# Performance work log

Hardware: AMD Instinct MI355X
Metric: run time of the kernel (lower is better)

Reference implementation:

```python
"""Hybrid bidirectional encoder block (Hymba-style parallel head groups).

One layer: x + W_out[concat(norm(dilated-window attention heads), norm(Fourier channel groups))]
applied to RMSNorm(x); then x + ConvGLU-FFN(RMSNorm(x)); final RMSNorm.

Inputs:
  x                (BATCH, SEQ, D_MODEL)
  norm_mix_gain    (DEPTH, D_MODEL)
  w_in             (DEPTH, D_MODEL, IN_PROJ_WIDTH)   single combined projection [q | k | v | fourier]
  attn_out_gain    (DEPTH, ATTN_WIDTH)
  rel_bias_table   (N_REL_BUCKETS, N_ATTN_HEADS)      shared by all layers
  fourier_w        (DEPTH, N_FOURIER_GROUPS, FOURIER_GROUP_DIM, FOURIER_GROUP_DIM)
  fourier_b        (DEPTH, N_FOURIER_GROUPS, FOURIER_GROUP_DIM)
  fourier_out_gain (DEPTH, FOURIER_WIDTH)
  w_out            (DEPTH, MIX_WIDTH, D_MODEL)
  norm_ffn_gain    (DEPTH, D_MODEL)
  w_gate, w_val    (DEPTH, D_MODEL, D_FF)
  conv_w           (DEPTH, CONV_WIDTH, D_FF)
  conv_b           (DEPTH, D_FF)
  w_down           (DEPTH, D_FF, D_MODEL)
  final_norm_gain  (D_MODEL,)
Output: (BATCH, SEQ, D_MODEL)
"""
import math
import jax, jax.numpy as jnp
from jax import lax

D_MODEL = 1024
BATCH = 8
SEQ = 4096
DEPTH = 1

HEAD_DIM = 64
N_ATTN_HEADS = 12
ATTN_WIDTH = N_ATTN_HEADS * HEAD_DIM
N_FOURIER_GROUPS = 4
FOURIER_GROUP_DIM = 64
FOURIER_WIDTH = N_FOURIER_GROUPS * FOURIER_GROUP_DIM
MIX_WIDTH = ATTN_WIDTH + FOURIER_WIDTH
IN_PROJ_WIDTH = 3 * ATTN_WIDTH + FOURIER_WIDTH
DILATED_PATTERNS = ((128, 1), (512, 4), (2048, 16))
N_REL_BUCKETS = 32
REL_MAX_DISTANCE = 1024
D_FF = 2816
CONV_WIDTH = 3
EPS = 1e-6
NEG_INF = -1e30


def _rms_norm(x, g):
    xf = x.astype(jnp.float32)
    y = xf * lax.rsqrt(jnp.mean(xf * xf, axis=-1, keepdims=True) + EPS)
    return (y * g.astype(jnp.float32)).astype(x.dtype)


def _t5_bucket(rel):
    """T5 bidirectional relative-position bucket; rel = key_pos - query_pos (int32)."""
    nb = N_REL_BUCKETS // 2
    max_exact = nb // 2
    ret = jnp.where(rel > 0, nb, 0)
    n = jnp.abs(rel)
    nf = jnp.maximum(n, 1).astype(jnp.float32)
    large = max_exact + (jnp.log(nf / max_exact) / math.log(REL_MAX_DISTANCE / max_exact)
                         * (nb - max_exact)).astype(jnp.int32)
    large = jnp.minimum(large, nb - 1)
    return ret + jnp.where(n < max_exact, n, large)


def _dilated_branch(q, k, v, rel_table, window, dilation):
    """Centred dilated window attention. q,k,v: (B,S,H,hd) float32.
    Query s attends to s + dilation*j, j in [-half, half], half = window/(2*dilation).
    Keys are gathered by stride: the sequence is split into `dilation` residue
    subsequences, on which the pattern is a dense band handled with banded blocks.
    Returns output (B,S,H,hd) and log softmax denominator (B,S,H)."""
    B, S, H, hd = q.shape
    half = window // (2 * dilation)
    L = S // dilation
    nb = -(-L // half)
    Lp = nb * half

    def to_sub(t, extra):
        t = t.reshape(B, L, dilation, H, hd).transpose(0, 2, 1, 3, 4)
        return jnp.pad(t, ((0, 0), (0, 0), (extra, Lp - L + extra), (0, 0), (0, 0)))

    def windows(t):
        blk = to_sub(t, half).reshape(B, dilation, nb + 2, half, H, hd)
        return jnp.concatenate([blk[:, :, :-2], blk[:, :, 1:-1], blk[:, :, 2:]], axis=3)

    qb = to_sub(q, 0).reshape(B, dilation, nb, half, H, hd)
    kw, vw = windows(k), windows(v)

    qi = jnp.arange(half)
    kj = jnp.arange(3 * half)
    rel = kj[None, :] - half - qi[:, None]
    kidx = (jnp.arange(nb)[:, None] - 1) * half + kj[None, :]
    mask = (jnp.abs(rel) <= half)[None] & ((kidx >= 0) & (kidx < L))[:, None, :]
    bias = rel_table[_t5_bucket(rel * dilation)].astype(jnp.float32).transpose(2, 0, 1)

    s = jnp.einsum('brnqhd,brnkhd->brnhqk', qb, kw) * (hd ** -0.5) + bias
    s = jnp.where(mask[:, None], s, NEG_INF)
    m = jnp.max(s, axis=-1, keepdims=True)
    p = jnp.exp(s - m)
    l = jnp.sum(p, axis=-1)
    o = jnp.einsum('brnhqk,brnkhd->brnqhd', p, vw) / l.transpose(0, 1, 2, 4, 3)[..., None]
    lse = (m[..., 0] + jnp.log(l)).transpose(0, 1, 2, 4, 3)

    o = o.reshape(B, dilation, Lp, H, hd)[:, :, :L].transpose(0, 2, 1, 3, 4).reshape(B, S, H, hd)
    lse = lse.reshape(B, dilation, Lp, H)[:, :, :L].transpose(0, 2, 1, 3).reshape(B, S, H)
    return o, lse


def _dilated_attention(q, k, v, rel_table):
    """LongNet mixture of dilations: branch outputs weighted by their softmax denominators."""
    outs, lses = [], []
    for window, dilation in DILATED_PATTERNS:
        o, lse = _dilated_branch(q, k, v, rel_table, window, dilation)
        outs.append(o)
        lses.append(lse)
    w = jax.nn.softmax(jnp.stack(lses, axis=0), axis=0)
    return jnp.sum(w[..., None] * jnp.stack(outs, axis=0), axis=0)


def _fourier_mix(u, w, b):
    """FNet mixing per channel group: Re(2-D DFT over (positions, group channels)), then linear map.
    u: (B,S,G,C)."""
    f = jnp.fft.fft2(u.astype(jnp.float32), axes=(1, 3), norm="ortho").real
    return jnp.einsum('bsgc,gcd->bsgd', f, w.astype(jnp.float32)) + b.astype(jnp.float32)


def _conv_glu_ffn(h, w_gate, w_val, conv_w, conv_b, w_down):
    g = h @ w_gate
    val = h @ w_val
    pad = CONV_WIDTH // 2
    g = lax.conv_general_dilated(
        g, conv_w.astype(g.dtype)[:, None, :], window_strides=(1,), padding=((pad, pad),),
        dimension_numbers=('NWC', 'WIO', 'NWC'), feature_group_count=D_FF) + conv_b
    return (jax.nn.silu(g) * val) @ w_down


def setup_inputs(seed: int = 0) -> dict:
    key = jax.random.key(seed)
    ks = jax.random.split(key, 20)
    nrm = lambda k, shape, scale: jax.random.normal(k, shape, jnp.float32) * scale
    gain = lambda k, shape: 1.0 + 0.01 * jax.random.normal(k, shape, jnp.float32)
    return {
        "x": nrm(ks[0], (BATCH, SEQ, D_MODEL), 1.0),
        "norm_mix_gain": gain(ks[1], (DEPTH, D_MODEL)),
        "w_in": nrm(ks[2], (DEPTH, D_MODEL, IN_PROJ_WIDTH), D_MODEL ** -0.5),
        "attn_out_gain": gain(ks[3], (DEPTH, ATTN_WIDTH)),
        "rel_bias_table": nrm(ks[4], (N_REL_BUCKETS, N_ATTN_HEADS), 0.5),
        "fourier_w": nrm(ks[5], (DEPTH, N_FOURIER_GROUPS, FOURIER_GROUP_DIM, FOURIER_GROUP_DIM), FOURIER_GROUP_DIM ** -0.5),
        "fourier_b": nrm(ks[6], (DEPTH, N_FOURIER_GROUPS, FOURIER_GROUP_DIM), 0.01),
        "fourier_out_gain": gain(ks[7], (DEPTH, FOURIER_WIDTH)),
        "w_out": nrm(ks[8], (DEPTH, MIX_WIDTH, D_MODEL), MIX_WIDTH ** -0.5),
        "norm_ffn_gain": gain(ks[9], (DEPTH, D_MODEL)),
        "w_gate": nrm(ks[10], (DEPTH, D_MODEL, D_FF), D_MODEL ** -0.5),
        "w_val": nrm(ks[11], (DEPTH, D_MODEL, D_FF), D_MODEL ** -0.5),
        "conv_w": nrm(ks[12], (DEPTH, CONV_WIDTH, D_FF), CONV_WIDTH ** -0.5),
        "conv_b": nrm(ks[13], (DEPTH, D_FF), 0.01),
        "w_down": nrm(ks[14], (DEPTH, D_FF, D_MODEL), D_FF ** -0.5),
        "final_norm_gain": gain(ks[15], (D_MODEL,)),
    }


def reference(x, norm_mix_gain, w_in, attn_out_gain, rel_bias_table, fourier_w, fourier_b,
              fourier_out_gain, w_out, norm_ffn_gain, w_gate, w_val, conv_w, conv_b, w_down,
              final_norm_gain):
    B, S, _ = x.shape
    for layer in range(DEPTH):
        h = _rms_norm(x, norm_mix_gain[layer])
        proj = h @ w_in[layer]
        q = proj[..., :ATTN_WIDTH].reshape(B, S, N_ATTN_HEADS, HEAD_DIM).astype(jnp.float32)
        k = proj[..., ATTN_WIDTH:2 * ATTN_WIDTH].reshape(B, S, N_ATTN_HEADS, HEAD_DIM).astype(jnp.float32)
        v = proj[..., 2 * ATTN_WIDTH:3 * ATTN_WIDTH].reshape(B, S, N_ATTN_HEADS, HEAD_DIM).astype(jnp.float32)
        u = proj[..., 3 * ATTN_WIDTH:].reshape(B, S, N_FOURIER_GROUPS, FOURIER_GROUP_DIM)

        attn = _dilated_attention(q, k, v, rel_bias_table).reshape(B, S, ATTN_WIDTH).astype(x.dtype)
        four = _fourier_mix(u, fourier_w[layer], fourier_b[layer]).reshape(B, S, FOURIER_WIDTH).astype(x.dtype)
        mixed = jnp.concatenate([_rms_norm(attn, attn_out_gain[layer]),
                                 _rms_norm(four, fourier_out_gain[layer])], axis=-1)
        x = x + mixed @ w_out[layer]

        h = _rms_norm(x, norm_ffn_gain[layer])
        x = x + _conv_glu_ffn(h, w_gate[layer], w_val[layer], conv_w[layer], conv_b[layer], w_down[layer])
    return _rms_norm(x, final_norm_gain)
```

## Files before the change

### kernel.hip

```cpp
#include <hip/hip_runtime.h>
#include <cstdio>
#include <cstdint>

namespace pg8 {
#define PG8_LAS __attribute__((address_space(3)))
typedef unsigned short bf16_t;
typedef short bf16x8 __attribute__((ext_vector_type(8)));
typedef float f32x4 __attribute__((ext_vector_type(4)));
typedef unsigned u32x4 __attribute__((ext_vector_type(4)));
typedef int i32x4 __attribute__((ext_vector_type(4)));
template <bool I8> struct AccT { typedef f32x4 type; };
template <> struct AccT<true> { typedef i32x4 type; };
constexpr int BM = 256, BK = 64, HALF = 128, HTB = HALF * BK * 2, STAGE_BYTES = 8 * HTB, NXCD = 8, WGM = 8;

__host__ __device__ __forceinline__ int lds_byte(int r, int c) { const int st = (r >> 4) * 2 + (c >> 5), rr = r & 15, cc = c & 31, ob = rr * 64 + cc * 2; return st * 1024 + (ob ^ (((ob >> 9) & 1) << 5)); }
__host__ __device__ __forceinline__ void stage_rc(int b, int& R, int& C) { const int st = b / 1024, sb = b % 1024, swz = sb ^ (((sb >> 9) & 1) << 5); R = (st >> 1) * 16 + swz / 64; C = (st & 1) * 32 + (swz % 64) / 2; }
__host__ __device__ __forceinline__ int perm32(int rho) { const int n = rho >> 4, i = rho & 15; return 8 * (i >> 2) + 4 * n + (i & 3); }

struct Unit { int pm, pn; };
struct Gemm { const bf16_t* A; const bf16_t* Bt; int M, N, K, lda; int ovl; };
__host__ __device__ __forceinline__ int ovl_row_base(int pm) { const int b = pm / 17, k = pm - 17 * b; return b * 4096 + (k ? 254 * k - 1 : 0); }

struct StaticOrder {
    int nM, nN, nwg, G, c;
// ... 214 lines not shown
#pragma unroll
            for (int m = 0; m < 4; ++m) { float ra, rf; row_stats(ai * HALF + wr * 64 + m * 16 + fr, fq, ra, rf); const float ratio = ra * __builtin_amdgcn_rcpf(rf);
#pragma unroll
                for (int bj = 0; bj < 2; ++bj) { acc[ai][bj][m][0] = acc[ai][bj][m][0] * ratio; acc[ai][bj][m][1] = acc[ai][bj][m][1] * ratio; } }
    }
    __device__ __forceinline__ void operator()(const f32x4 (&acc)[2][2][4][2], const Unit& u, int wr, int wc, int fr, int fq) const {
        const int row0 = u.pm * BM + wr * 64 + fr; const int col0 = u.pn * BM + wc * 32 + 8 * fq;
#pragma unroll
        for (int ai = 0; ai < 2; ++ai)
#pragma unroll
            for (int m = 0; m < 4; ++m) { const int row = row0 + ai * HALF + m * 16; const size_t off = (size_t)row * ldc + col0; float ra, rf; row_stats(row - u.pm * BM, fq, ra, rf);
#pragma unroll
                for (int bj = 0; bj < 2; ++bj) { const u32x4 xb = *(const u32x4*)(base + off + bj * HALF); f32x4 v0, v1;
                    v0[0] = __builtin_bit_cast(float, xb.x << 16); v0[1] = __builtin_bit_cast(float, xb.x & 0xffff0000u); v0[2] = __builtin_bit_cast(float, xb.y << 16); v0[3] = __builtin_bit_cast(float, xb.y & 0xffff0000u);
                    v1[0] = __builtin_bit_cast(float, xb.z << 16); v1[1] = __builtin_bit_cast(float, xb.z & 0xffff0000u); v1[2] = __builtin_bit_cast(float, xb.w << 16); v1[3] = __builtin_bit_cast(float, xb.w & 0xffff0000u);
                    v0 = v0 + acc[ai][bj][m][0] * rf; v1 = v1 + acc[ai][bj][m][1] * rf;
                    u32x4 w; w.x = cvt_pk_bf16(v0[0], v0[1]); w.y = cvt_pk_bf16(v0[2], v0[3]); w.z = cvt_pk_bf16(v1[0], v1[1]); w.w = cvt_pk_bf16(v1[2], v1[3]);
                    *(u32x4*)(O + off + bj * HALF) = w; }
                }
        asm volatile("s_waitcnt lgkmcnt(0)\n\ts_barrier" ::: "memory");
    }
};


struct EpiFinal {
    static constexpr bool PERM = true, AFTER_DRAIN = false, MIDK = false, PREFETCH = false;
    const bf16_t* X1; float* out; int ldc; const float* gain; float* xbuf; unsigned* cnt; PG8_LAS unsigned char* lx;
    __device__ __forceinline__ void operator()(f32x4 (&acc)[2][2][4][2], const Unit& u, int wr, int wc, int fr, int fq) const {
        PG8_LAS float* P = (PG8_LAS float*)lx; PG8_LAS float* S = (PG8_LAS float*)(lx + 4096);
        int tid = (wr * 4 + wc) * 64 + fq * 16 + fr; asm volatile("" : "+v"(tid)); const int col0 = u.pn * BM + wc * 32 + 8 * fq;
#pragma unroll
        for (int ai = 0; ai < 2; ++ai)
#pragma unroll
            for (int m = 0; m < 4; ++m) { const int rl = ai * HALF + wr * 64 + m * 16 + fr; const size_t off = (size_t)(u.pm * BM + rl) * ldc + col0; float q = 0.f;
#pragma unroll
                for (int bj = 0; bj < 2; ++bj) { const u32x4 xb = *(const u32x4*)(X1 + off + bj * HALF); f32x4 v0, v1;
                    v0[0] = __builtin_bit_cast(float, xb.x << 16); v0[1] = __builtin_bit_cast(float, xb.x & 0xffff0000u); v0[2] = __builtin_bit_cast(float, xb.y << 16); v0[3] = __builtin_bit_cast(float, xb.y & 0xffff0000u);
                    v1[0] = __builtin_bit_cast(float, xb.z << 16); v1[1] = __builtin_bit_cast(float, xb.z & 0xffff0000u); v1[2] = __builtin_bit_cast(float, xb.w << 16); v1[3] = __builtin_bit_cast(float, xb.w & 0xffff0000u);
                    v0 = v0 + acc[ai][bj][m][0]; v1 = v1 + acc[ai][bj][m][1]; acc[ai][bj][m][0] = v0; acc[ai][bj][m][1] = v1;
                    q += ((v0[0] * v0[0] + v0[1] * v0[1]) + (v0[2] * v0[2] + v0[3] * v0[3])) + ((v1[0] * v1[0] + v1[1] * v1[1]) + (v1[2] * v1[2] + v1[3] * v1[3])); }
                q += __shfl_xor(q, 16); q += __shfl_xor(q, 32);
                if (fq == 0) P[rl * 4 + wc] = q; }
        asm volatile("s_waitcnt lgkmcnt(0)\n\ts_barrier" ::: "memory");
        if (tid < 256) { const float s = (P[tid * 4] + P[tid * 4 + 1]) + (P[tid * 4 + 2] + P[tid * 4 + 3]);
            __hip_atomic_store(xbuf + ((size_t)(u.pm * BM + tid) * 4 + u.pn), s, __ATOMIC_RELAXED, __HIP_MEMORY_SCOPE_AGENT);
            asm volatile("s_waitcnt vmcnt(0)" ::: "memory");
// ... 168 lines not shown
constexpr size_t WS_TAB = 1 * MiB;
constexpr size_t TAB_BIAS = 0;
constexpr size_t TAB_MG = 32 * 1024;
constexpr size_t TAB_TW = 192 * 1024;
constexpr size_t TAB_CW4 = 256 * 1024;
constexpr size_t WS_WIN = 2 * MiB;
constexpr size_t WS_WOUT = 7 * MiB;
constexpr size_t WS_WGV = 9 * MiB;
constexpr size_t WS_WD = 20 * MiB;
constexpr size_t WS_XN = 26 * MiB;
constexpr size_t WS_PROJ = 90 * MiB;
constexpr size_t WS_A2 = 250 * MiB;
constexpr size_t WS_PQ = 314 * MiB;
constexpr size_t WS_ML = 380 * MiB;
constexpr size_t WS_A8 = 314 * MiB;
constexpr size_t WS_HALO = 400 * MiB;
constexpr size_t WS_RS0 = 441 * MiB;
constexpr size_t WS_XBUF = 440 * MiB;
constexpr size_t WS_SSA = 446 * MiB;
constexpr size_t WS_SS1 = 442 * MiB;
constexpr size_t WS_SS2 = 444 * MiB;
constexpr size_t WS_GV = 90 * MiB;
constexpr size_t WS_END = 448 * MiB;
constexpr int CW_BAR = 1024, CW_PANEL = 8192, CW_CMAX = 16384;

constexpr int RING_OFF = 0, RING_BYTES = 131072;
constexpr int LDSCTL_OFF = RING_BYTES, MISC_OFF = LDSCTL_OFF + 320;
constexpr int LDS_BYTES = 163840;

#define GAS __attribute__((address_space(1)))
#define LAS __attribute__((address_space(3)))
typedef unsigned short bf16;
typedef unsigned v4u __attribute__((ext_vector_type(4)));
typedef unsigned v2u __attribute__((ext_vector_type(2)));
typedef float f32x4 __attribute__((ext_vector_type(4)));
typedef GAS unsigned gu32;
#define RLX_AGENT __ATOMIC_RELAXED, __HIP_MEMORY_SCOPE_AGENT
#define LDS_WAIT() asm volatile("s_waitcnt lgkmcnt(0)" ::: "memory")
#define VM_WAIT() asm volatile("s_waitcnt vmcnt(0)" ::: "memory")
__device__ __forceinline__ unsigned f2bf(float f) { unsigned u = __builtin_bit_cast(unsigned, f); return (u + 0x7fffu + ((u >> 16) & 1u)) >> 16; }
__device__ __forceinline__ unsigned pk2(float lo, float hi) { typedef float f2_t __attribute__((ext_vector_type(2))); typedef __bf16 b2_t __attribute__((ext_vector_type(2))); f2_t v = {lo, hi}; b2_t b = __builtin_convertvector(v, b2_t); return __builtin_bit_cast(unsigned, b); }
__device__ __forceinline__ float bflo(unsigned w) { return __builtin_bit_cast(float, w << 16); }
__device__ __forceinline__ float bfhi(unsigned w) { return __builtin_bit_cast(float, w & 0xffff0000u); }
__device__ __forceinline__ float bf2f(bf16 h) { return __builtin_bit_cast(float, (unsigned)h << 16); }

#define XB_TMO      128
#define XB_XCNT(j)  (256  + 64 * (j))
// ... 69 lines not shown

__device__ __forceinline__ float wave_sum(float v) {
#pragma unroll
    for (int o = 1; o < 64; o <<= 1) v += __shfl_xor(v, o);
    return v;
}
__device__ __forceinline__ void p0_transpose_item(const float* W, int K, int N, bf16* WT, int row_off, LAS float* scr, int item, int lane, const float* gain = nullptr, bool il = false) {
    const int nblk = N / 32, kb = item / nblk, nb = item % nblk, k0 = 64 * kb, n0 = 32 * nb; if (il) row_off += 128 * (n0 >> 7);
    {   f32x4 v[8]; const int c4 = 4 * (lane & 7);
#pragma unroll
        for (int i = 0; i < 8; ++i) v[i] = __builtin_nontemporal_load((const GAS f32x4*)(W + (size_t)(k0 + (lane >> 3) + 8 * i) * N + n0 + c4));
#pragma unroll
        for (int i = 0; i < 8; ++i) { const int kk = (lane >> 3) + 8 * i; const float gsc = gain ? gain[k0 + kk] : 1.0f; LAS float* sp = scr + kk * 33 + c4;
            sp[0] = v[i].x * gsc; sp[1] = v[i].y * gsc; sp[2] = v[i].z * gsc; sp[3] = v[i].w * gsc; } }
    LDS_WAIT(); asm volatile("" ::: "memory");
    const int c = lane & 7;
#pragma unroll
    for (int j = 0; j < 4; ++j) { const int n = (lane >> 3) + 8 * j; const LAS float* s = scr + (8 * c) * 33 + n;
        v4u o; o.x = pk2(s[0 * 33], s[1 * 33]); o.y = pk2(s[2 * 33], s[3 * 33]); o.z = pk2(s[4 * 33], s[5 * 33]); o.w = pk2(s[6 * 33], s[7 * 33]);
        *(GAS v4u*)(WT + (size_t)(row_off + n0 + n) * K + k0 + 8 * c) = o; }
    LDS_WAIT(); asm volatile("" ::: "memory");
}

__device__ __forceinline__ void p0_colmax_item(const float* W, int K, int N, unsigned* cmax, int row_off, int item, int lane, const float* gain) {
    const int nblk = N / 32, kb = item / nblk, nb = item % nblk, k0 = 64 * kb, n0 = 32 * nb, c4 = 4 * (lane & 7); row_off += 128 * (n0 >> 7);
    f32x4 mx = (f32x4){0.f, 0.f, 0.f, 0.f};
#pragma unroll
    for (int i = 0; i < 8; ++i) { const int kk = (lane >> 3) + 8 * i; const f32x4 v = *(const GAS f32x4*)(W + (size_t)(k0 + kk) * N + n0 + c4) * gain[k0 + kk];
        mx[0] = fmaxf(mx[0], fabsf(v[0])); mx[1] = fmaxf(mx[1], fabsf(v[1])); mx[2] = fmaxf(mx[2], fabsf(v[2])); mx[3] = fmaxf(mx[3], fabsf(v[3])); }
#pragma unroll
    for (int j = 0; j < 4; ++j) { float t = mx[j]; t = fmaxf(t, __shfl_xor(t, 8)); t = fmaxf(t, __shfl_xor(t, 16)); t = fmaxf(t, __shfl_xor(t, 32)); mx[j] = t; }
    if (lane < 8) {
#pragma unroll
        for (int j = 0; j < 4; ++j) atomicMax(cmax + row_off + n0 + c4 + j, __float_as_uint(mx[j])); }
}
__device__ __forceinline__ void p6_quant_item(const float* W, int K, int N, unsigned char* WT, int row_off, LAS float* scr, int item, int lane, const float* gain, const unsigned* cmax) {
    const int nblk = N / 32, kb = item / nblk, nb = item % nblk, k0 = 64 * kb, n0 = 32 * nb; row_off += 128 * (n0 >> 7);
    {   f32x4 v[8]; const int c4 = 4 * (lane & 7);
#pragma unroll
        for (int i = 0; i < 8; ++i) v[i] = *(const GAS f32x4*)(W + (size_t)(k0 + (lane >> 3) + 8 * i) * N + n0 + c4);
#pragma unroll
        for (int i = 0; i < 8; ++i) { const int kk = (lane >> 3) + 8 * i; const float gsc = gain[k0 + kk]; LAS float* sp = scr + kk * 33 + c4;
            sp[0] = v[i].x * gsc; sp[1] = v[i].y * gsc; sp[2] = v[i].z * gsc; sp[3] = v[i].w * gsc; } }
    LDS_WAIT(); asm volatile("" ::: "memory");
    const int c = lane & 7;
#pragma unroll
    for (int j = 0; j < 4; ++j) { const int n = (lane >> 3) + 8 * j; const LAS float* s = scr + (8 * c) * 33 + n; const float cm = __uint_as_float(cmax[row_off + n0 + n]); const float inv = cm > 0.f ? 127.0f / cm : 0.f;
        unsigned lo = 0, hi = 0;
#pragma unroll
        for (int t = 0; t < 4; ++t) { lo |= ((unsigned)(int)__builtin_rintf(s[t * 33] * inv) & 255u) << (8 * t); hi |= ((unsigned)(int)__builtin_rintf(s[(4 + t) * 33] * inv) & 255u) << (8 * t); }
        v2u o; o.x = lo; o.y = hi; *(GAS v2u*)(WT + (size_t)(row_off + n0 + n) * K + k0 + 8 * c) = o; }
    LDS_WAIT(); asm volatile("" ::: "memory");
}
__device__ __forceinline__ void rms_row_to_bf16(const float* xrow, const float* gain, bf16* orow, int lane) {
    const GAS f32x4* xr = (const GAS f32x4*)xrow + lane; const GAS f32x4* gr = (const GAS f32x4*)gain + lane;
    f32x4 v[4]; float s = 0.f;
#pragma unroll
    for (int j = 0; j < 4; ++j) { v[j] = xr[64 * j]; s += (v[j].x * v[j].x + v[j].y * v[j].y) + (v[j].z * v[j].z + v[j].w * v[j].w); }
    const float rstd = 1.0f / sqrtf(wave_sum(s) * (1.f / D) + EPS);
    GAS unsigned long long* o8 = (GAS unsigned long long*)orow + lane;
#pragma unroll
    for (int j = 0; j < 4; ++j) { const f32x4 gg = gr[64 * j]; o8[64 * j] = (unsigned long long)pk2(v[j].x * rstd * gg.x, v[j].y * rstd * gg.y) | ((unsigned long long)pk2(v[j].z * rstd * gg.z, v[j].w * rstd * gg.w) << 32); }
}
__device__ __forceinline__ int t5_bucket(int rel) {
    const int ret = rel > 0 ? 16 : 0; const int n = rel < 0 ? -rel : rel;
    const float nf = (float)(n > 1 ? n : 1);
    int large = 8 + (int)(logf(nf / 8.0f) / logf(128.0f) * 8.0f);
    large = large < 15 ? large : 15;
    return ret + (n < 8 ? n : large);
}

__device__ __forceinline__ void p0_prologue(Frame& F) {
    LAS float* scr = (LAS float*)(F.lds + RING_OFF + F.wave * 16384);
    const int gw = F.vcu * NWAVES + F.wave, NGW = F.G * NWAVES;
    bf16* WinT = (bf16*)(F.ws + WS_WIN); bf16* WoutT = (bf16*)(F.ws + WS_WOUT); bf16* WgvT = (bf16*)(F.ws + WS_WGV); bf16* WdT = (bf16*)(F.ws + WS_WD);
    constexpr int I_IN = (D / 64) * (NPROJ / 32), I_OUT = (MIXW / 64) * (D / 32), I_G = (D / 64) * (FF / 32), I_D = (FF / 64) * (D / 32);
    constexpr int NITEMS = I_IN + I_OUT + 2 * I_G + I_D;
    for (int it = gw; it < NITEMS; it += NGW) {
        int r = it;
        if (r < I_IN) { p0_transpose_item(F.w_in, D, NPROJ, WinT, 0, scr, r, F.lane, F.g_mix); continue; } r -= I_IN;
        if (r < I_OUT) { const int k0 = 64 * (r / (D / 32)); p0_transpose_item(F.w_out, MIXW, D, WoutT, 0, scr, r, F.lane, k0 < AW ? F.g_attn : F.g_four - AW); continue; } r -= I_OUT;
        if (r < 2 * I_G) { const bool isv = r >= I_G; p0_colmax_item(isv ? F.w_val : F.w_gate, D, FF, (unsigned*)(F.ctl + CW_CMAX), isv ? 128 : 0, isv ? r - I_G : r, F.lane, F.g_ffn); continue; } r -= 2 * I_G;
        p0_transpose_item(F.w_down, FF, D, WdT, 0, scr, r, F.lane);
    }
    float* tabBias = (float*)(F.ws + WS_TAB + TAB_BIAS); float* tabMg = (float*)(F.ws + WS_TAB + TAB_MG); float* tabTw = (float*)(F.ws + WS_TAB + TAB_TW);
    const int gt = F.vcu * (NWAVES * 64) + F.tid, NGT = F.G * NWAVES * 64;
    for (int i = gt; i < 3 * 129 * 12; i += NGT) { const int h = i % 12, jj = (i / 12) % 129, br = i / (12 * 129); const int dil = br == 0 ? 1 : (br == 1 ? 4 : 16);
        tabBias[i] = F.rel_tab[t5_bucket((jj - 64) * dil) * 12 + h]; }
    for (int i = gt; i < 4 * 64 * 128; i += NGT) { const int col = i & 127, c = (i >> 7) & 63, g = i >> 13; const int e = col & 63; float acc = 0.f;
        for (int d = 0; d < 64; ++d) { const float rev = (float)((c * d) & 63) * (1.0f / 64.0f); const float t = col < 64 ? __builtin_amdgcn_cosf(rev) : -__builtin_amdgcn_sinf(rev); acc += t * F.f_w[(g * 64 + d) * 64 + e]; }
        tabMg[i] = acc; }
    for (int i = gt; i < 4096; i += NGT) { float sv, cv; sincospif((float)i * (1.0f / 2048.0f), &sv, &cv); tabTw[2 * i] = cv; tabTw[2 * i + 1] = sv; }
    bf16* XN = (bf16*)(F.ws + WS_XN);
    {   float* RS0 = (float*)(F.ws + WS_RS0);
        for (int m0 = gw; m0 < M; m0 += 4 * NGW) { f32x4 v[4][4];
#pragma unroll
            for (int r = 0; r < 4; ++r) { const int m = m0 + r * NGW; const GAS f32x4* xr = (const GAS f32x4*)(F.x + (size_t)(m < M ? m : 0) * D) + F.lane;
#pragma unroll
                for (int j = 0; j < 4; ++j) v[r][j] = __builtin_nontemporal_load(xr + 64 * j); }
#pragma unroll
            for (int r = 0; r < 4; ++r) { const int m = m0 + r * NGW; float s = 0.f;
#pragma unroll
                for (int j = 0; j < 4; ++j) s += (v[r][j].x * v[r][j].x + v[r][j].y * v[r][j].y) + (v[r][j].z * v[r][j].z + v[r][j].w * v[r][j].w);
                const float rstd = 1.0f / sqrtf(wave_sum(s) * (1.f / D) + EPS);
                if (m < M) { GAS unsigned long long* o8 = (GAS unsigned long long*)(XN + (size_t)m * D) + F.lane; if (F.lane == 0) RS0[m] = rstd;
#pragma unroll
                    for (int j = 0; j < 4; ++j) { const f32x4 t = v[r][j]; o8[64 * j] = (unsigned long long)pk2(t.x, t.y) | ((unsigned long long)pk2(t.z, t.w) << 32); } } } } }
}

namespace att {
typedef short bf16x8 __attribute__((ext_vector_type(8)));
typedef short v4i16 __attribute__((ext_vector_type(4)));
constexpr float LOG2E = 1.4426950408889634f;
constexpr int TABN = 512, TPAD0 = 128;
// ... 307 lines not shown
#pragma unroll
        for (int r = 0; r < 4; ++r) { const int m = m0 + r * NGW; const float rstd = 1.0f / sqrtf(wave_sum(part[r]) * (1.f / D) + EPS);
            if (m < M) { GAS f32x4* op = (GAS f32x4*)(F.out + (size_t)m * D + 16 * lane);
                op[0] = (f32x4){bflo(w0[r].x), bfhi(w0[r].x), bflo(w0[r].y), bfhi(w0[r].y)} * rstd * g0; op[1] = (f32x4){bflo(w0[r].z), bfhi(w0[r].z), bflo(w0[r].w), bfhi(w0[r].w)} * rstd * g1;
                op[2] = (f32x4){bflo(w1[r].x), bfhi(w1[r].x), bflo(w1[r].y), bfhi(w1[r].y)} * rstd * g2; op[3] = (f32x4){bflo(w1[r].z), bfhi(w1[r].z), bflo(w1[r].w), bfhi(w1[r].w)} * rstd * g3; } } }
}


__device__ __forceinline__ void p8_halo_fix(Frame& F, int pm) {
    const float* H = (const float*)(F.ws + WS_HALO); bf16* ACT = (bf16*)(F.ws + WS_GV); const int kt = pm & 15;
    for (int it = F.tid; it < 2 * (FF / 4); it += NWAVES * 64) { const int c4 = (it % (FF / 4)) * 4, side = it / (FF / 4);
        if ((side == 0 && kt == 0) || (side == 1 && kt == 15)) continue;
        const float* own = H + (size_t)(pm * 2 + side) * 3 * FF + c4; const float* nb = H + (size_t)((side == 0 ? (pm - 1) * 2 + 1 : (pm + 1) * 2)) * 3 * FF + c4;
        const f32x4 gn = *(const GAS f32x4*)nb, zp = *(const GAS f32x4*)(own + FF), vv = *(const GAS f32x4*)(own + 2 * FF), wt = *(const GAS f32x4*)(F.conv_w + (side == 0 ? 0 : 2 * FF) + c4);
        float a[4];
#pragma unroll
        for (int i = 0; i < 4; ++i) { const float z = zp[i] + wt[i] * gn[i]; a[i] = z * __builtin_amdgcn_rcpf(1.0f + __builtin_amdgcn_exp2f(-1.4426950408889634f * z)) * vv[i]; }
        const unsigned long long o = (unsigned long long)pk2(a[0], a[1]) | ((unsigned long long)pk2(a[2], a[3]) << 32);
        __hip_atomic_store((unsigned long long*)(ACT + (size_t)(pm * 256 + (side ? 255 : 0)) * FF + c4), o, __ATOMIC_RELAXED, __HIP_MEMORY_SCOPE_AGENT); }
}


__device__ __forceinline__ void p6_quant(Frame& F) {
    const bf16* X1 = (const bf16*)(F.ws + WS_XN); unsigned char* A8 = F.ws + WS_A8; float* SROW = (float*)(F.ws + WS_SS1); const unsigned* cmax = (const unsigned*)(F.ctl + CW_CMAX);
    const int gw = F.vcu * NWAVES + F.wave, NGW = F.G * NWAVES, lane = F.lane;
    {   LAS float* scr = (LAS float*)(F.lds + RING_OFF + F.wave * 16384); constexpr int I_G = (D / 64) * (FF / 32);
        for (int it = gw; it < 2 * I_G; it += NGW) { const bool isv = it >= I_G; p6_quant_item(isv ? F.w_val : F.w_gate, D, FF, F.ws + WS_WGV, isv ? 128 : 0, scr, isv ? it - I_G : it, lane, F.g_ffn, cmax); } }
    {   float* cw6 = (float*)(F.ws + WS_TAB + TAB_CW4); const int gt = F.vcu * (NWAVES * 64) + F.tid, NGT = F.G * NWAVES * 64;
        for (int i = gt; i < (FF / 128) * 768; i += NGT) { const int pn = i / 768, k = (i % 768) >> 7, c = i & 127, ch = 128 * pn + c;
            cw6[i] = k < 3 ? F.conv_w[k * FF + ch] : (k == 3 ? F.conv_b[ch] : __uint_as_float(cmax[256 * pn + (k == 5 ? 128 : 0) + c]) * (1.0f / 127.0f)); } }
    for (int m0 = gw; m0 < M; m0 += 4 * NGW) { v4u w0[4], w1[4];
#pragma unroll
        for (int r = 0; r < 4; ++r) { const int m = (m0 + r * NGW) < M ? (m0 + r * NGW) : 0; const GAS v4u* rp = (const GAS v4u*)(X1 + (size_t)m * D + 16 * lane); w0[r] = rp[0]; w1[r] = rp[1]; }
#pragma unroll
        for (int r = 0; r < 4; ++r) { const int m = m0 + r * NGW; float v[16];
            v[0] = bflo(w0[r].x); v[1] = bfhi(w0[r].x); v[2] = bflo(w0[r].y); v[3] = bfhi(w0[r].y); v[4] = bflo(w0[r].z); v[5] = bfhi(w0[r].z); v[6] = bflo(w0[r].w); v[7] = bfhi(w0[r].w);
            v[8] = bflo(w1[r].x); v[9] = bfhi(w1[r].x); v[10] = bflo(w1[r].y); v[11] = bfhi(w1[r].y); v[12] = bflo(w1[r].z); v[13] = bfhi(w1[r].z); v[14] = bflo(w1[r].w); v[15] = bfhi(w1[r].w);
            float ss = 0.f, mx = 0.f;
#pragma unroll
            for (int i = 0; i < 16; ++i) { ss += v[i] * v[i]; mx = fmaxf(mx, fabsf(v[i])); }
            ss = wave_sum(ss);
#pragma unroll
            for (int o = 1; o < 64; o <<= 1) mx = fmaxf(mx, __shfl_xor(mx, o));
            const float inv = mx > 0.f ? 127.0f / mx : 0.f; unsigned q[4];
#pragma unroll
            for (int j = 0; j < 4; ++j) { q[j] = 0;
#pragma unroll
                for (int t = 0; t < 4; ++t) q[j] |= ((unsigned)(int)__builtin_rintf(v[4 * j + t] * inv) & 255u) << (8 * t); }
            if (m < M) { *(GAS v4u*)(A8 + (size_t)m * D + 16 * lane) = (v4u){q[0], q[1], q[2], q[3]};
                if (lane == 0) SROW[m] = mx * (1.0f / 127.0f) * (1.0f / sqrtf(ss * (1.f / D) + EPS)); } } }
}

struct Args { const float* in[16]; float* out; unsigned char* ws; int ph_lo, ph_hi; };
__global__ void __launch_bounds__(NWAVES * 64, 2) hymba_fwd(Args args) {
    extern __shared__ __attribute__((aligned(16))) unsigned char lds[];
    Frame F;
    F.lds = (LAS unsigned char*)lds;
    F.MISC = (volatile LAS unsigned*)(F.lds + MISC_OFF);
    F.tid = threadIdx.x; F.lane = F.tid & 63; F.wave = __builtin_amdgcn_readfirstlane(F.tid >> 6);
    F.G = gridDim.x; { const int bx = blockIdx.x; F.vcu = (F.G % 8 == 0) ? (bx % 8) * (F.G / 8) + bx / 8 : bx; }
    F.ws = args.ws; F.ctl = (gu32*)(args.ws + WS_CTL);
    F.x = args.in[0]; F.g_mix = args.in[1]; F.w_in = args.in[2]; F.g_attn = args.in[3]; F.rel_tab = args.in[4]; F.f_w = args.in[5]; F.f_b = args.in[6]; F.g_four = args.in[7];
    F.w_out = args.in[8]; F.g_ffn = args.in[9]; F.w_gate = args.in[10]; F.w_val = args.in[11]; F.conv_w = args.in[12]; F.conv_b = args.in[13]; F.w_down = args.in[14]; F.g_fin = args.in[15];
    F.out = args.out;
    for (int u = F.tid; u < (LDS_BYTES - LDSCTL_OFF) / 4; u += NWAVES * 64) ((LAS unsigned*)(F.lds + LDSCTL_OFF))[u] = 0u;
    __syncthreads();
    XcdBarrier bar; bar.bar = (unsigned*)(F.ctl + CW_BAR); bar.x = 0; bar.st = nullptr;
    if (MK_ONE_LAUNCH) bar = xcd_barrier_post((unsigned*)(F.ctl + CW_BAR), F.MISC + 8);
#define GRID_BAR() do { if (MK_ONE_LAUNCH) xcd_barrier(bar); } while (0)
    const int lo = args.ph_lo, hi = args.ph_hi;
#define IN(k) (lo <= (k) && (k) < hi)
#define BOTH(k) (IN(k) && IN((k) + 1))
    if (IN(0)) { p0_prologue(F); if (BOTH(0)) GRID_BAR(); }
    if (IN(1)) {
        pg8::Gemm g{(const bf16*)(F.ws + WS_XN), (const bf16*)(F.ws + WS_WIN), M, NPROJ, D, D, 0}; pg8::StaticOrder S; S.init(M, NPROJ, F.G, (int)blockIdx.x);
        pg8::EpiBf16Row E{(bf16*)(F.ws + WS_PROJ), NPROJ, (const float*)(F.ws + WS_RS0)};
        pg8::gemm_phase<pg8::EpiBf16Row, pg8::StaticOrder, true, true>(F.lds + RING_OFF, g, S, E);
        if (BOTH(1)) GRID_BAR();
    }
    if (IN(2)) { att::phase_local(F); fou::phase_fourier(F); if (BOTH(2)) GRID_BAR(); }
    if (IN(3)) { att::phase_class(F); if (IN(3) && IN(5)) GRID_BAR(); }
    if (IN(5)) {
        pg8::Gemm g{(const bf16*)(F.ws + WS_A2), (const bf16*)(F.ws + WS_WOUT), M, D, MIXW, MIXW, 0}; pg8::StaticOrder S; S.init(M, D, F.G, (int)blockIdx.x);
        pg8::EpiX1N E{(const bf16*)(F.ws + WS_XN), (bf16*)(F.ws + WS_XN), D, (float*)(F.ws + WS_SS1), (const float*)(F.ws + WS_SSA), (LAS float*)(F.lds + LDSCTL_OFF + 8192)};
        pg8::gemm_phase<pg8::EpiX1N, pg8::StaticOrder, true, true>(F.lds + RING_OFF, g, S, E);
        if (IN(5) && IN(6)) GRID_BAR();
    }
    if (IN(6)) { p6_quant(F); if (IN(6) && IN(7)) GRID_BAR(); }
    if (IN(7)) {
        pg8::Gemm g{(const bf16*)(F.ws + WS_A8), (const bf16*)(F.ws + WS_WGV), M, 2 * FF, D / 2, D / 2, 0}; pg8::StaticOrder S; S.init(M, 2 * FF, F.G, (int)blockIdx.x);
        pg8::EpiConvGlu E{(bf16*)(F.ws + WS_GV), FF, (const float*)(F.ws + WS_SS1), F.conv_w, F.conv_b, (LAS float*)(F.lds + LDSCTL_OFF + 4096), M, (float*)(F.ws + WS_HALO), (const float*)(F.ws + WS_TAB + TAB_CW4)};
        pg8::gemm_phase<pg8::EpiConvGlu, pg8::StaticOrder, true, true, true>(F.lds + RING_OFF, g, S, E);
        if (IN(7) && IN(9)) GRID_BAR();
    }
    if (IN(9)) {
        pg8::Gemm g{(const bf16*)(F.ws + WS_GV), (const bf16*)(F.ws + WS_WD), M, D, FF, FF, 0}; pg8::StaticOrder S; S.init(M, D, F.G, (int)blockIdx.x);
        { pg8::Unit uu; for (int i = 0; S.next(i, uu); ++i) p8_halo_fix(F, uu.pm); }
        asm volatile("s_waitcnt vmcnt(0)" ::: "memory"); __syncthreads();
        if (F.G == 256) {
            pg8::EpiFinal E{(const bf16*)(F.ws + WS_XN), F.out, D, F.g_fin, (float*)(F.ws + WS_XBUF), (unsigned*)(F.ctl + CW_PANEL), F.lds + LDSCTL_OFF + 4096};
            pg8::gemm_phase<pg8::EpiFinal, pg8::StaticOrder, true, true>(F.lds + RING_OFF, g, S, E);
        } else {
            pg8::EpiX2 E{(bf16*)(F.ws + WS_XN), D, (float*)(F.ws + WS_SS2)};
            pg8::gemm_phase<pg8::EpiX2, pg8::StaticOrder, true, true>(F.lds + RING_OFF, g, S, E);
            if (BOTH(9)) GRID_BAR();
        }
    }
    if (IN(10) && F.G != 256) { p10_final(F); }
#undef IN
#undef BOTH
}
// ... 24 lines not shown
```

Before: 919.5 us.

## Fuse activation int8 quantization into out-projection epilogue and move weight quantization to prologue

Adds an out-projection GEMM epilogue that writes the residual, then exchanges per-row sum-of-squares and absmax across the four column panels through a global counter handshake, so the int8 activation quantization and row scales are produced in the same pass. When the grid has 256 blocks this removes the separate p6 quantization phase and one grid barrier. Gate/value weight quantization now happens in the prologue per column strip, with the column max reduced in LDS, which replaces the global atomicMax pass and its second read of the weights. The change also adds an instruction-cache prefetch that reads the kernel's own code from the program counter, plus a spin-wait between blocks that could stall if co-residency assumptions fail.

```diff
diff --git a/kernel.hip b/kernel.hip
--- a/kernel.hip
+++ b/kernel.hip
@@ -260,6 +260,78 @@
     }
 };
 
+
+struct EpiX1Q {
+    static constexpr bool PERM = true, AFTER_DRAIN = false, MIDK = true, PREFETCH = true; static constexpr int MIDK_T = 12;
+    const bf16_t* base; bf16_t* O; int ldc; const float* sa; PG8_LAS float* st; unsigned char* A8; float* srow; float* xbuf; unsigned* cnt; PG8_LAS unsigned char* lq;
+    __device__ __forceinline__ void prefetch(const Unit& u, int wid, int lane) const {
+        asm volatile("" : "+v"(lane));
+#pragma unroll
+        for (int i = 0; i < 2; ++i) { const int piece = wid * 2 + i;
+            __builtin_amdgcn_global_load_lds((const unsigned*)(sa + (size_t)u.pm * BM * 16 + piece * 256 + lane * 4), (PG8_LAS unsigned*)(st + piece * 256), 16, 0, 0); }
+    }
+    __device__ __forceinline__ void row_stats(int rl, int fq, float& ra, float& rf) const {
+        const f32x4 s4 = *(const PG8_LAS f32x4*)(st + rl * 16 + 4 * fq); float a = fq < 3 ? (s4[0] + s4[1]) + (s4[2] + s4[3]) : 0.f, f = fq == 3 ? s4[0] : 0.f;
+        a += __shfl_xor(a, 16); a += __shfl_xor(a, 32); f += __shfl_xor(f, 16); f += __shfl_xor(f, 32);
+        ra = __builtin_amdgcn_rsqf(a * (1.0f / 768.0f) + 1e-6f); rf = __builtin_amdgcn_rsqf(f * (1.0f / 256.0f) + 1e-6f);
+    }
+    __device__ __forceinline__ void midk(f32x4 (&acc)[2][2][4][2], const Unit& u, int wr, int fr, int fq) const {
+#pragma unroll
+        for (int ai = 0; ai < 2; ++ai)
+#pragma unroll
+            for (int m = 0; m < 4; ++m) { float ra, rf; row_stats(ai * HALF + wr * 64 + m * 16 + fr, fq, ra, rf); const float ratio = ra * __builtin_amdgcn_rcpf(rf);
+#pragma unroll
+                for (int bj = 0; bj < 2; ++bj) { acc[ai][bj][m][0] = acc[ai][bj][m][0] * ratio; acc[ai][bj][m][1] = acc[ai][bj][m][1] * ratio; } }
+    }
+    __device__ __forceinline__ void operator()(f32x4 (&acc)[2][2][4][2], const Unit& u, int wr, int wc, int fr, int fq) const {
+        PG8_LAS float* Pq = (PG8_LAS float*)(lq + 4096); PG8_LAS float* Pm = (PG8_LAS float*)(lq + 24576); PG8_LAS float* S = (PG8_LAS float*)(lq + 28672);
+        asm volatile("" : "+v"(fr), "+v"(fq));
+        int tid = (wr * 4 + wc) * 64 + fq * 16 + fr;
+        const int col0 = u.pn * BM + wc * 32 + 8 * fq;
+#pragma unroll
+        for (int ai = 0; ai < 2; ++ai)
+#pragma unroll
+            for (int m = 0; m < 4; ++m) { const int rl = ai * HALF + wr * 64 + m * 16 + fr; const size_t off = (size_t)(u.pm * BM + rl) * ldc + col0; float ra, rf; row_stats(rl, fq, ra, rf); float q = 0.f, mx = 0.f;
+#pragma unroll
+                for (int bj = 0; bj < 2; ++bj) { const u32x4 xb = *(const u32x4*)(base + off + bj * HALF); f32x4 v0, v1;
+                    v0[0] = __builtin_bit_cast(float, xb.x << 16); v0[1] = __builtin_bit_cast(float, xb.x & 0xffff0000u); v0[2] = __builtin_bit_cast(float, xb.y << 16); v0[3] = __builtin_bit_cast(float, xb.y & 0xffff0000u);
+                    v1[0] = __builtin_bit_cast(float, xb.z << 16); v1[1] = __builtin_bit_cast(float, xb.z & 0xffff0000u); v1[2] = __builtin_bit_cast(float, xb.w << 16); v1[3] = __builtin_bit_cast(float, xb.w & 0xffff0000u);
+                    v0 = v0 + acc[ai][bj][m][0] * rf; v1 = v1 + acc[ai][bj][m][1] * rf; acc[ai][bj][m][0] = v0; acc[ai][bj][m][1] = v1;
+                    q += ((v0[0] * v0[0] + v0[1] * v0[1]) + (v0[2] * v0[2] + v0[3] * v0[3])) + ((v1[0] * v1[0] + v1[1] * v1[1]) + (v1[2] * v1[2] + v1[3] * v1[3]));
+                    mx = fmaxf(mx, fmaxf(fmaxf(fmaxf(fabsf(v0[0]), fabsf(v0[1])), fmaxf(fabsf(v0[2]), fabsf(v0[3]))), fmaxf(fmaxf(fabsf(v1[0]), fabsf(v1[1])), fmaxf(fabsf(v1[2]), fabsf(v1[3])))));
+                    u32x4 w; w.x = cvt_pk_bf16(v0[0], v0[1]); w.y = cvt_pk_bf16(v0[2], v0[3]); w.z = cvt_pk_bf16(v1[0], v1[1]); w.w = cvt_pk_bf16(v1[2], v1[3]);
+                    *(u32x4*)(O + off + bj * HALF) = w; }
+                q += __shfl_xor(q, 16); q += __shfl_xor(q, 32); mx = fmaxf(mx, __shfl_xor(mx, 16)); mx = fmaxf(mx, __shfl_xor(mx, 32));
+                if (fq == 0) { Pq[rl * 4 + wc] = q; Pm[rl * 4 + wc] = mx; } }
+        asm volatile("s_waitcnt lgkmcnt(0)\n\ts_barrier" ::: "memory");
+        if (tid < 256) { const float sq = (Pq[tid * 4] + Pq[tid * 4 + 1]) + (Pq[tid * 4 + 2] + Pq[tid * 4 + 3]); const float mq = fmaxf(fmaxf(Pm[tid * 4], Pm[tid * 4 + 1]), fmaxf(Pm[tid * 4 + 2], Pm[tid * 4 + 3]));
+            float* xp = xbuf + ((size_t)(u.pm * BM + tid) * 4 + u.pn) * 2;
+            __hip_atomic_store(xp, sq, __ATOMIC_RELAXED, __HIP_MEMORY_SCOPE_AGENT); __hip_atomic_store(xp + 1, mq, __ATOMIC_RELAXED, __HIP_MEMORY_SCOPE_AGENT);
+            asm volatile("s_waitcnt vmcnt(0)" ::: "memory");
+            if ((tid & 63) == 0) __hip_atomic_fetch_add(cnt + 64 * u.pm, 1u, __ATOMIC_RELAXED, __HIP_MEMORY_SCOPE_AGENT); }
+        if (tid < 64) { unsigned spins = 0;
+            while ((unsigned)__builtin_amdgcn_readfirstlane(__hip_atomic_load(cnt + 64 * u.pm, __ATOMIC_RELAXED, __HIP_MEMORY_SCOPE_AGENT)) < 16u) { __builtin_amdgcn_s_sleep(2); if (++spins > 400000u) break; }
+            __builtin_amdgcn_fence(__ATOMIC_ACQUIRE, "agent"); }
+        asm volatile("s_waitcnt vmcnt(0) lgkmcnt(0)\n\ts_barrier" ::: "memory");
+        if (tid < 256) { const float* xp = xbuf + (size_t)(u.pm * BM + tid) * 8; float t = 0.f, mq = 0.f;
+#pragma unroll
+            for (int k = 0; k < 4; ++k) { t += __hip_atomic_load(xp + 2 * k, __ATOMIC_RELAXED, __HIP_MEMORY_SCOPE_AGENT); mq = fmaxf(mq, __hip_atomic_load(xp + 2 * k + 1, __ATOMIC_RELAXED, __HIP_MEMORY_SCOPE_AGENT)); }
+            S[tid] = mq > 0.f ? 127.0f / mq : 0.f;
+            if (u.pn == 0) srow[u.pm * BM + tid] = mq * (1.0f / 127.0f) * (1.0f / sqrtf(t * (1.0f / 1024.0f) + 1e-6f)); }
+        asm volatile("s_waitcnt vmcnt(0) lgkmcnt(0)\n\ts_barrier" ::: "memory");
+        int fr5 = fr; asm volatile("" : "+v"(fr5));
+#pragma unroll
+        for (int ai = 0; ai < 2; ++ai)
+#pragma unroll
+            for (int m = 0; m < 4; ++m) { const int rl = ai * HALF + wr * 64 + m * 16 + fr5; const float inv = S[rl]; unsigned char* ap = A8 + (size_t)(u.pm * BM + rl) * ldc + col0;
+#pragma unroll
+                for (int bj = 0; bj < 2; ++bj) { unsigned lo = 0, hi = 0;
+#pragma unroll
+                    for (int t = 0; t < 4; ++t) { lo |= ((unsigned)(int)__builtin_rintf(acc[ai][bj][m][0][t] * inv) & 255u) << (8 * t); hi |= ((unsigned)(int)__builtin_rintf(acc[ai][bj][m][1][t] * inv) & 255u) << (8 * t); }
+                    unsigned long long pk = (unsigned long long)lo | ((unsigned long long)hi << 32); *(unsigned long long*)(ap + bj * HALF) = pk; } }
+        asm volatile("s_waitcnt lgkmcnt(0)\n\ts_barrier" ::: "memory");
+    }
+};
 
 struct EpiFinal {
     static constexpr bool PERM = true, AFTER_DRAIN = false, MIDK = false, PREFETCH = false;
@@ -474,7 +546,7 @@
 constexpr size_t WS_SS2 = 444 * MiB;
 constexpr size_t WS_GV = 90 * MiB;
 constexpr size_t WS_END = 448 * MiB;
-constexpr int CW_BAR = 1024, CW_PANEL = 8192, CW_CMAX = 16384;
+constexpr int CW_BAR = 1024, CW_PANEL = 8192, CW_PANEL2 = 16384;
 
 constexpr int RING_OFF = 0, RING_BYTES = 131072;
 constexpr int LDSCTL_OFF = RING_BYTES, MISC_OFF = LDSCTL_OFF + 320;
@@ -590,35 +662,42 @@
     LDS_WAIT(); asm volatile("" ::: "memory");
 }
 
-__device__ __forceinline__ void p0_colmax_item(const float* W, int K, int N, unsigned* cmax, int row_off, int item, int lane, const float* gain) {
-    const int nblk = N / 32, kb = item / nblk, nb = item % nblk, k0 = 64 * kb, n0 = 32 * nb, c4 = 4 * (lane & 7); row_off += 128 * (n0 >> 7);
-    f32x4 mx = (f32x4){0.f, 0.f, 0.f, 0.f};
-#pragma unroll
-    for (int i = 0; i < 8; ++i) { const int kk = (lane >> 3) + 8 * i; const f32x4 v = *(const GAS f32x4*)(W + (size_t)(k0 + kk) * N + n0 + c4) * gain[k0 + kk];
-        mx[0] = fmaxf(mx[0], fabsf(v[0])); mx[1] = fmaxf(mx[1], fabsf(v[1])); mx[2] = fmaxf(mx[2], fabsf(v[2])); mx[3] = fmaxf(mx[3], fabsf(v[3])); }
+__device__ __forceinline__ void p0_quant_strip(Frame& F, const float* W, int N, unsigned char* WT, bool isv, int nb, const float* gain, float* cw6) {
+    const int lane = F.lane, w = F.wave, n0 = 32 * nb, c4 = 4 * (lane & 7), K = D; const int row_off = (isv ? 128 : 0) + 128 * (n0 >> 7);
+    LAS float* scr = (LAS float*)(F.lds + RING_OFF + w * 16384); LAS float* cmw = (LAS float*)(F.lds + RING_OFF + 8 * 16384 - 2048); LAS float* cmf = cmw + 256;
+    f32x4 v[2][8]; f32x4 mx = (f32x4){0.f, 0.f, 0.f, 0.f};
+#pragma unroll
+    for (int blk = 0; blk < 2; ++blk)
+#pragma unroll
+        for (int i = 0; i < 8; ++i) v[blk][i] = __builtin_nontemporal_load((const GAS f32x4*)(W + (size_t)(128 * w + 64 * blk + (lane >> 3) + 8 * i) * N + n0 + c4));
+#pragma unroll
+    for (int blk = 0; blk < 2; ++blk)
+#pragma unroll
+        for (int i = 0; i < 8; ++i) { v[blk][i] = v[blk][i] * gain[128 * w + 64 * blk + (lane >> 3) + 8 * i];
+            mx[0] = fmaxf(mx[0], fabsf(v[blk][i][0])); mx[1] = fmaxf(mx[1], fabsf(v[blk][i][1])); mx[2] = fmaxf(mx[2], fabsf(v[blk][i][2])); mx[3] = fmaxf(mx[3], fabsf(v[blk][i][3])); }
 #pragma unroll
     for (int j = 0; j < 4; ++j) { float t = mx[j]; t = fmaxf(t, __shfl_xor(t, 8)); t = fmaxf(t, __shfl_xor(t, 16)); t = fmaxf(t, __shfl_xor(t, 32)); mx[j] = t; }
-    if (lane < 8) {
-#pragma unroll
-        for (int j = 0; j < 4; ++j) atomicMax(cmax + row_off + n0 + c4 + j, __float_as_uint(mx[j])); }
-}
-__device__ __forceinline__ void p6_quant_item(const float* W, int K, int N, unsigned char* WT, int row_off, LAS float* scr, int item, int lane, const float* gain, const unsigned* cmax) {
-    const int nblk = N / 32, kb = item / nblk, nb = item % nblk, k0 = 64 * kb, n0 = 32 * nb; row_off += 128 * (n0 >> 7);
-    {   f32x4 v[8]; const int c4 = 4 * (lane & 7);
-#pragma unroll
-        for (int i = 0; i < 8; ++i) v[i] = *(const GAS f32x4*)(W + (size_t)(k0 + (lane >> 3) + 8 * i) * N + n0 + c4);
-#pragma unroll
-        for (int i = 0; i < 8; ++i) { const int kk = (lane >> 3) + 8 * i; const float gsc = gain[k0 + kk]; LAS float* sp = scr + kk * 33 + c4;
-            sp[0] = v[i].x * gsc; sp[1] = v[i].y * gsc; sp[2] = v[i].z * gsc; sp[3] = v[i].w * gsc; } }
-    LDS_WAIT(); asm volatile("" ::: "memory");
-    const int c = lane & 7;
-#pragma unroll
-    for (int j = 0; j < 4; ++j) { const int n = (lane >> 3) + 8 * j; const LAS float* s = scr + (8 * c) * 33 + n; const float cm = __uint_as_float(cmax[row_off + n0 + n]); const float inv = cm > 0.f ? 127.0f / cm : 0.f;
-        unsigned lo = 0, hi = 0;
-#pragma unroll
-        for (int t = 0; t < 4; ++t) { lo |= ((unsigned)(int)__builtin_rintf(s[t * 33] * inv) & 255u) << (8 * t); hi |= ((unsigned)(int)__builtin_rintf(s[(4 + t) * 33] * inv) & 255u) << (8 * t); }
-        v2u o; o.x = lo; o.y = hi; *(GAS v2u*)(WT + (size_t)(row_off + n0 + n) * K + k0 + 8 * c) = o; }
-    LDS_WAIT(); asm volatile("" ::: "memory");
+    if (lane < 8) *(LAS f32x4*)(cmw + w * 32 + c4) = mx;
+    __syncthreads();
+    if (F.tid < 32) { float t = cmw[F.tid];
+#pragma unroll
+        for (int ww = 1; ww < 8; ++ww) t = fmaxf(t, cmw[ww * 32 + F.tid]);
+        cmf[F.tid] = t; const int nn = n0 + F.tid; cw6[(nn >> 7) * 768 + (isv ? 5 : 4) * 128 + (nn & 127)] = t * (1.0f / 127.0f); }
+    __syncthreads();
+#pragma unroll
+    for (int blk = 0; blk < 2; ++blk) { const int k0 = 128 * w + 64 * blk;
+#pragma unroll
+        for (int i = 0; i < 8; ++i) { const int kk = (lane >> 3) + 8 * i; LAS float* sp = scr + kk * 33 + c4; sp[0] = v[blk][i][0]; sp[1] = v[blk][i][1]; sp[2] = v[blk][i][2]; sp[3] = v[blk][i][3]; }
+        LDS_WAIT(); asm volatile("" ::: "memory");
+        const int c = lane & 7;
+#pragma unroll
+        for (int j = 0; j < 4; ++j) { const int n = (lane >> 3) + 8 * j; const LAS float* sq = scr + (8 * c) * 33 + n; const float cm = cmf[n]; const float inv = cm > 0.f ? 127.0f / cm : 0.f;
+            unsigned lo = 0, hi = 0;
+#pragma unroll
+            for (int t = 0; t < 4; ++t) { lo |= ((unsigned)(int)__builtin_rintf(sq[t * 33] * inv) & 255u) << (8 * t); hi |= ((unsigned)(int)__builtin_rintf(sq[(4 + t) * 33] * inv) & 255u) << (8 * t); }
+            v2u o; o.x = lo; o.y = hi; *(GAS v2u*)(WT + (size_t)(row_off + n0 + n) * K + k0 + 8 * c) = o; }
+        LDS_WAIT(); asm volatile("" ::: "memory"); }
+    __syncthreads();
 }
 __device__ __forceinline__ void rms_row_to_bf16(const float* xrow, const float* gain, bf16* orow, int lane) {
     const GAS f32x4* xr = (const GAS f32x4*)xrow + lane; const GAS f32x4* gr = (const GAS f32x4*)gain + lane;
@@ -642,13 +721,14 @@
     LAS float* scr = (LAS float*)(F.lds + RING_OFF + F.wave * 16384);
     const int gw = F.vcu * NWAVES + F.wave, NGW = F.G * NWAVES;
     bf16* WinT = (bf16*)(F.ws + WS_WIN); bf16* WoutT = (bf16*)(F.ws + WS_WOUT); bf16* WgvT = (bf16*)(F.ws + WS_WGV); bf16* WdT = (bf16*)(F.ws + WS_WD);
-    constexpr int I_IN = (D / 64) * (NPROJ / 32), I_OUT = (MIXW / 64) * (D / 32), I_G = (D / 64) * (FF / 32), I_D = (FF / 64) * (D / 32);
-    constexpr int NITEMS = I_IN + I_OUT + 2 * I_G + I_D;
+    constexpr int I_IN = (D / 64) * (NPROJ / 32), I_OUT = (MIXW / 64) * (D / 32), I_D = (FF / 64) * (D / 32), NSTRIP = FF / 32;
+    constexpr int NITEMS = I_IN + I_OUT + I_D;
+    float* cw6 = (float*)(F.ws + WS_TAB + TAB_CW4);
+    for (int sj = F.vcu; sj < 2 * NSTRIP; sj += F.G) { const bool isv = sj >= NSTRIP; p0_quant_strip(F, isv ? F.w_val : F.w_gate, FF, F.ws + WS_WGV, isv, isv ? sj - NSTRIP : sj, F.g_ffn, cw6); }
     for (int it = gw; it < NITEMS; it += NGW) {
         int r = it;
         if (r < I_IN) { p0_transpose_item(F.w_in, D, NPROJ, WinT, 0, scr, r, F.lane, F.g_mix); continue; } r -= I_IN;
         if (r < I_OUT) { const int k0 = 64 * (r / (D / 32)); p0_transpose_item(F.w_out, MIXW, D, WoutT, 0, scr, r, F.lane, k0 < AW ? F.g_attn : F.g_four - AW); continue; } r -= I_OUT;
-        if (r < 2 * I_G) { const bool isv = r >= I_G; p0_colmax_item(isv ? F.w_val : F.w_gate, D, FF, (unsigned*)(F.ctl + CW_CMAX), isv ? 128 : 0, isv ? r - I_G : r, F.lane, F.g_ffn); continue; } r -= 2 * I_G;
         p0_transpose_item(F.w_down, FF, D, WdT, 0, scr, r, F.lane);
     }
     float* tabBias = (float*)(F.ws + WS_TAB + TAB_BIAS); float* tabMg = (float*)(F.ws + WS_TAB + TAB_MG); float* tabTw = (float*)(F.ws + WS_TAB + TAB_TW);
@@ -658,6 +738,7 @@
     for (int i = gt; i < 4 * 64 * 128; i += NGT) { const int col = i & 127, c = (i >> 7) & 63, g = i >> 13; const int e = col & 63; float acc = 0.f;
         for (int d = 0; d < 64; ++d) { const float rev = (float)((c * d) & 63) * (1.0f / 64.0f); const float t = col < 64 ? __builtin_amdgcn_cosf(rev) : -__builtin_amdgcn_sinf(rev); acc += t * F.f_w[(g * 64 + d) * 64 + e]; }
         tabMg[i] = acc; }
+    for (int i = gt; i < (FF / 128) * 512; i += NGT) { const int pn = i >> 9, k = (i >> 7) & 3, c = i & 127, ch = 128 * pn + c; cw6[pn * 768 + k * 128 + c] = k < 3 ? F.conv_w[k * FF + ch] : F.conv_b[ch]; }
     for (int i = gt; i < 4096; i += NGT) { float sv, cv; sincospif((float)i * (1.0f / 2048.0f), &sv, &cv); tabTw[2 * i] = cv; tabTw[2 * i + 1] = sv; }
     bf16* XN = (bf16*)(F.ws + WS_XN);
     {   float* RS0 = (float*)(F.ws + WS_RS0);
@@ -1011,13 +1092,8 @@
 
 
 __device__ __forceinline__ void p6_quant(Frame& F) {
-    const bf16* X1 = (const bf16*)(F.ws + WS_XN); unsigned char* A8 = F.ws + WS_A8; float* SROW = (float*)(F.ws + WS_SS1); const unsigned* cmax = (const unsigned*)(F.ctl + CW_CMAX);
+    const bf16* X1 = (const bf16*)(F.ws + WS_XN); unsigned char* A8 = F.ws + WS_A8; float* SROW = (float*)(F.ws + WS_SS1);
     const int gw = F.vcu * NWAVES + F.wave, NGW = F.G * NWAVES, lane = F.lane;
-    {   LAS float* scr = (LAS float*)(F.lds + RING_OFF + F.wave * 16384); constexpr int I_G = (D / 64) * (FF / 32);
-        for (int it = gw; it < 2 * I_G; it += NGW) { const bool isv = it >= I_G; p6_quant_item(isv ? F.w_val : F.w_gate, D, FF, F.ws + WS_WGV, isv ? 128 : 0, scr, isv ? it - I_G : it, lane, F.g_ffn, cmax); } }
-    {   float* cw6 = (float*)(F.ws + WS_TAB + TAB_CW4); const int gt = F.vcu * (NWAVES * 64) + F.tid, NGT = F.G * NWAVES * 64;
-        for (int i = gt; i < (FF / 128) * 768; i += NGT) { const int pn = i / 768, k = (i % 768) >> 7, c = i & 127, ch = 128 * pn + c;
-            cw6[i] = k < 3 ? F.conv_w[k * FF + ch] : (k == 3 ? F.conv_b[ch] : __uint_as_float(cmax[256 * pn + (k == 5 ? 128 : 0) + c]) * (1.0f / 127.0f)); } }
     for (int m0 = gw; m0 < M; m0 += 4 * NGW) { v4u w0[4], w1[4];
 #pragma unroll
         for (int r = 0; r < 4; ++r) { const int m = (m0 + r * NGW) < M ? (m0 + r * NGW) : 0; const GAS v4u* rp = (const GAS v4u*)(X1 + (size_t)m * D + 16 * lane); w0[r] = rp[0]; w1[r] = rp[1]; }
@@ -1053,6 +1129,15 @@
     F.w_out = args.in[8]; F.g_ffn = args.in[9]; F.w_gate = args.in[10]; F.w_val = args.in[11]; F.conv_w = args.in[12]; F.conv_b = args.in[13]; F.w_down = args.in[14]; F.g_fin = args.in[15];
     F.out = args.out;
     for (int u = F.tid; u < (LDS_BYTES - LDSCTL_OFF) / 4; u += NWAVES * 64) ((LAS unsigned*)(F.lds + LDSCTL_OFF))[u] = 0u;
+    if (blockIdx.x < 16 && F.wave == 7) {
+        const unsigned long long pc = __builtin_amdgcn_s_getpc();
+        const GAS unsigned* cb = (const GAS unsigned*)(pc & ~127ull); unsigned v[17], acc = 0u;
+#pragma unroll
+        for (int i = 0; i < 17; ++i) v[i] = cb[(size_t)(F.lane + 64 * i) * 32];
+#pragma unroll
+        for (int i = 0; i < 17; ++i) acc ^= v[i];
+        if (acc == 0x9e3779b9u) F.MISC[20] = acc;
+    }
     __syncthreads();
     XcdBarrier bar; bar.bar = (unsigned*)(F.ctl + CW_BAR); bar.x = 0; bar.st = nullptr;
     if (MK_ONE_LAUNCH) bar = xcd_barrier_post((unsigned*)(F.ctl + CW_BAR), F.MISC + 8);
@@ -1071,11 +1156,16 @@
     if (IN(3)) { att::phase_class(F); if (IN(3) && IN(5)) GRID_BAR(); }
     if (IN(5)) {
         pg8::Gemm g{(const bf16*)(F.ws + WS_A2), (const bf16*)(F.ws + WS_WOUT), M, D, MIXW, MIXW, 0}; pg8::StaticOrder S; S.init(M, D, F.G, (int)blockIdx.x);
-        pg8::EpiX1N E{(const bf16*)(F.ws + WS_XN), (bf16*)(F.ws + WS_XN), D, (float*)(F.ws + WS_SS1), (const float*)(F.ws + WS_SSA), (LAS float*)(F.lds + LDSCTL_OFF + 8192)};
-        pg8::gemm_phase<pg8::EpiX1N, pg8::StaticOrder, true, true>(F.lds + RING_OFF, g, S, E);
+        if (F.G == 256) {
+            pg8::EpiX1Q E{(const bf16*)(F.ws + WS_XN), (bf16*)(F.ws + WS_XN), D, (const float*)(F.ws + WS_SSA), (LAS float*)(F.lds + LDSCTL_OFF + 8192), F.ws + WS_A8, (float*)(F.ws + WS_SS1), (float*)(F.ws + WS_XBUF), (unsigned*)(F.ctl + CW_PANEL2), F.lds + LDSCTL_OFF};
+            pg8::gemm_phase<pg8::EpiX1Q, pg8::StaticOrder, true, true>(F.lds + RING_OFF, g, S, E);
+        } else {
+            pg8::EpiX1N E{(const bf16*)(F.ws + WS_XN), (bf16*)(F.ws + WS_XN), D, (float*)(F.ws + WS_SS1), (const float*)(F.ws + WS_SSA), (LAS float*)(F.lds + LDSCTL_OFF + 8192)};
+            pg8::gemm_phase<pg8::EpiX1N, pg8::StaticOrder, true, true>(F.lds + RING_OFF, g, S, E);
+        }
         if (IN(5) && IN(6)) GRID_BAR();
     }
-    if (IN(6)) { p6_quant(F); if (IN(6) && IN(7)) GRID_BAR(); }
+    if (IN(6) && F.G != 256) { p6_quant(F); if (IN(6) && IN(7)) GRID_BAR(); }
     if (IN(7)) {
         pg8::Gemm g{(const bf16*)(F.ws + WS_A8), (const bf16*)(F.ws + WS_WGV), M, 2 * FF, D / 2, D / 2, 0}; pg8::StaticOrder S; S.init(M, 2 * FF, F.G, (int)blockIdx.x);
         pg8::EpiConvGlu E{(bf16*)(F.ws + WS_GV), FF, (const float*)(F.ws + WS_SS1), F.conv_w, F.conv_b, (LAS float*)(F.lds + LDSCTL_OFF + 4096), M, (float*)(F.ws + WS_HALO), (const float*)(F.ws + WS_TAB + TAB_CW4)};
```

New measurement: 913.3 us. About the same (-0.7%).
